# Optimization experiments

Hardware: AMD Instinct MI355X
Metric: run time of the kernel (lower is better)

Reference implementation:

```python
import math
import jax, jax.numpy as jnp
from jax import lax

D_MODEL = 1024
BATCH = 4
SEQ = 4096
DEPTH = 2

GRID_W = 64
CTX_LEN = 256
Q_BLOCK = 128
ROPE_THETA = 10000.0
EPS = 1e-6

A_HEADS = 8
A_KV_HEADS = 2
A_GROUP = A_HEADS // A_KV_HEADS
A_HEAD_DIM = 64
A_WIDTH = A_HEADS * A_HEAD_DIM

S5_CH = 512
S5_GROUP_CH = 16
S5_GROUPS = S5_CH // S5_GROUP_CH
S5_STATE = 64

C_HEADS = 8
C_NOPE = 64
C_ROPE = 32
C_VDIM = 64
C_Q_RANK = 768
C_KV_RANK = 256
C_QK_DIM = C_NOPE + C_ROPE
C_WIDTH = C_HEADS * C_VDIM

D_FF = 4 * D_MODEL
N_BRANCH = 3
N_MOD = 6
DEEPNORM_ALPHA = (2.0 * DEPTH) ** 0.25
DEEPNORM_BETA = (8.0 * DEPTH) ** -0.25

OFF_AK = 0
OFF_AV = OFF_AK + A_KV_HEADS * A_HEAD_DIM
OFF_CKV = OFF_AV + A_KV_HEADS * A_HEAD_DIM
OFF_CKR = OFF_CKV + C_KV_RANK
OFF_U = OFF_CKR + C_ROPE
N_STATE_COLS = OFF_U + S5_CH
OFF_AQ = N_STATE_COLS
OFF_CQ = OFF_AQ + A_WIDTH
OFF_GATE = OFF_CQ + C_Q_RANK
N_IN_COLS = OFF_GATE + N_BRANCH * D_MODEL


def layer_norm(x, g=None, b=None):
    x32 = x.astype(jnp.float32)
    mu = jnp.mean(x32, axis=-1, keepdims=True)
    var = jnp.mean(jnp.square(x32 - mu), axis=-1, keepdims=True)
    y = (x32 - mu) * lax.rsqrt(var + EPS)
    if g is not None:
        y = y * g.astype(jnp.float32) + b.astype(jnp.float32)
    return y.astype(x.dtype)


def rms_norm(x, g):
    x32 = x.astype(jnp.float32)
    y = x32 * lax.rsqrt(jnp.mean(jnp.square(x32), axis=-1, keepdims=True) + EPS)
    return (y * g.astype(jnp.float32)).astype(x.dtype)


def modulate(x, shift, scale):
    return layer_norm(x) * (1.0 + scale) + shift


def post_norm(x, y, g, b):
    return layer_norm(DEEPNORM_ALPHA * x + y, g, b)


def axial_rope_tables(rows, dim):
    half = dim // 2
    inv = ROPE_THETA ** (-jnp.arange(0, half, 2, dtype=jnp.float32) / half)
    row = jnp.repeat(jnp.arange(rows, dtype=jnp.float32), GRID_W)
    col = jnp.tile(jnp.arange(GRID_W, dtype=jnp.float32), rows)
    ang_r = row[:, None] * inv
    ang_c = col[:, None] * inv
    ang = jnp.concatenate([ang_r, ang_r, ang_c, ang_c], axis=-1)
    return jnp.cos(ang), jnp.sin(ang)


def apply_rope(x, cos, sin):
    half = x.shape[-1] // 2
    q = half // 2

    def rot(v):
        return jnp.concatenate([-v[..., q:], v[..., :q]], axis=-1)

    xr = jnp.concatenate([rot(x[..., :half]), rot(x[..., half:])], axis=-1)
    out = x.astype(jnp.float32) * cos[:, None, :] + xr.astype(jnp.float32) * sin[:, None, :]
    return out.astype(x.dtype)


def block_attention(q, k, v, scale):
    bsz, kvh, grp, lq, dk = q.shape
    nb = lq // Q_BLOCK
    qb = jnp.moveaxis(q.reshape(bsz, kvh, grp, nb, Q_BLOCK, dk), 3, 0)

    def one_block(qblk):
        s = jnp.einsum('bhgqd,bhkd->bhgqk', qblk, k, preferred_element_type=jnp.float32) * scale
        p = jax.nn.softmax(s, axis=-1).astype(v.dtype)
        return jnp.einsum('bhgqk,bhkd->bhgqd', p, v)

    o = lax.map(one_block, qb)
    return jnp.moveaxis(o, 0, 3).reshape(bsz, kvh, grp, lq, v.shape[-1])


def gqa_kv(proj, k_gain, rope):
    bsz, L = proj.shape[:2]
    k = rms_norm(proj[..., OFF_AK:OFF_AV].reshape(bsz, L, A_KV_HEADS, A_HEAD_DIM), k_gain)
    v = proj[..., OFF_AV:OFF_CKV].reshape(bsz, L, A_KV_HEADS, A_HEAD_DIM)
    if rope is not None:
        k = apply_rope(k, *rope)
    return k.transpose(0, 2, 1, 3), v.transpose(0, 2, 1, 3)


def mla_kv(proj, kv_a_gain, w_kvb, rope):
    bsz, L = proj.shape[:2]
    c_kv = rms_norm(proj[..., OFF_CKV:OFF_CKR], kv_a_gain)
    kv = (c_kv @ w_kvb).reshape(bsz, L, C_HEADS, C_NOPE + C_VDIM)
    k_nope, v = kv[..., :C_NOPE], kv[..., C_NOPE:]
    k_rope = proj[..., OFF_CKR:OFF_U][:, :, None, :]
    if rope is not None:
        k_rope = apply_rope(k_rope, *rope)
    k = jnp.concatenate([k_nope, jnp.broadcast_to(k_rope, (bsz, L, C_HEADS, C_ROPE))], axis=-1)
    return k.transpose(0, 2, 1, 3), v.transpose(0, 2, 1, 3)


def attend_queries(proj, ka, va, kc, vc, lp, rope_a, rope_c):
    bsz, L = proj.shape[:2]
    qa = rms_norm(proj[..., OFF_AQ:OFF_CQ].reshape(bsz, L, A_HEADS, A_HEAD_DIM), lp['a_q_gain'])
    if rope_a is not None:
        qa = apply_rope(qa, *rope_a)
    qa = qa.reshape(bsz, L, A_KV_HEADS, A_GROUP, A_HEAD_DIM).transpose(0, 2, 3, 1, 4)
    oa = block_attention(qa, ka, va, A_HEAD_DIM ** -0.5)
    ya = oa.transpose(0, 3, 1, 2, 4).reshape(bsz, L, A_WIDTH)
    cq = rms_norm(proj[..., OFF_CQ:OFF_GATE], lp['c_q_a_gain'])
    qc = (cq @ lp['c_w_qb']).reshape(bsz, L, C_HEADS, C_QK_DIM)
    q_nope, q_rope = qc[..., :C_NOPE], qc[..., C_NOPE:]
    if rope_c is not None:
        q_rope = apply_rope(q_rope, *rope_c)
    qc = jnp.concatenate([q_nope, q_rope], axis=-1).transpose(0, 2, 1, 3)[:, :, None]
    oc = block_attention(qc, kc, vc, C_QK_DIM ** -0.5)
    yc = oc[:, :, 0].transpose(0, 2, 1, 3).reshape(bsz, L, C_WIDTH)
    return ya, yc


def s5_discretize(a_re, a_im, log_dt, b_re, b_im):
    f32 = jnp.float32
    a_re, a_im = a_re.astype(f32), a_im.astype(f32)
    dt = jnp.exp(log_dt.astype(f32))[:, None]
    mag = jnp.exp(a_re * dt)
    abar_r = mag * jnp.cos(a_im * dt)
    abar_i = mag * jnp.sin(a_im * dt)
    den = a_re * a_re + a_im * a_im
    nr = abar_r - 1.0
    coef_r = (nr * a_re + abar_i * a_im) / den
    coef_i = (abar_i * a_re - nr * a_im) / den
    b_re, b_im = b_re.astype(f32), b_im.astype(f32)
    bbar_r = coef_r[..., None] * b_re - coef_i[..., None] * b_im
    bbar_i = coef_r[..., None] * b_im + coef_i[..., None] * b_re
    return abar_r, abar_i, bbar_r, bbar_i


def _complex_affine_combine(earlier, later):
    a1r, a1i, b1r, b1i = earlier
    a2r, a2i, b2r, b2i = later
    return (a1r * a2r - a1i * a2i,
            a1r * a2i + a1i * a2r,
            a2r * b1r - a2i * b1i + b2r,
            a2r * b1i + a2i * b1r + b2i)


def s5_states(u, disc, x0, reverse):
    abar_r, abar_i, bbar_r, bbar_i = disc
    u32 = u.astype(jnp.float32)
    bu_r = jnp.einsum('blgc,gpc->blgp', u32, bbar_r)
    bu_i = jnp.einsum('blgc,gpc->blgp', u32, bbar_i)
    L = u.shape[1]
    ar = jnp.broadcast_to(abar_r, (1, L) + abar_r.shape)
    ai = jnp.broadcast_to(abar_i, (1, L) + abar_i.shape)
    cum_r, cum_i, s_r, s_i = lax.associative_scan(
        _complex_affine_combine, (ar, ai, bu_r, bu_i), axis=1, reverse=reverse)
    if x0 is not None:
        x0r, x0i = x0[0][:, None], x0[1][:, None]
        s_r = s_r + cum_r * x0r - cum_i * x0i
        s_i = s_i + cum_r * x0i + cum_i * x0r
    return s_r, s_i


def s5_readout(s_r, s_i, c_re, c_im):
    return (jnp.einsum('gcp,blgp->blgc', c_re.astype(jnp.float32), s_r)
            - jnp.einsum('gcp,blgp->blgc', c_im.astype(jnp.float32), s_i))


def s5_input(proj):
    return proj[..., OFF_U:N_STATE_COLS].reshape(proj.shape[0], proj.shape[1], S5_GROUPS, S5_GROUP_CH)


def s5_glu(ys, u, d, w_glu):
    y = ys + d.astype(jnp.float32).reshape(S5_GROUPS, S5_GROUP_CH) * u.astype(jnp.float32)
    y = y.reshape(u.shape[0], u.shape[1], S5_CH).astype(u.dtype)
    h = jax.nn.gelu(y) @ w_glu
    a, g = jnp.split(h, 2, axis=-1)
    return a * jax.nn.sigmoid(g)


def merge_branches(proj, ya, ys, yc, lp):
    bsz, L = proj.shape[:2]
    g = jax.nn.sigmoid(proj[..., OFF_GATE:]).reshape(bsz, L, N_BRANCH, D_MODEL)
    merged = (g[..., 0, :] * (ya @ lp['w_branch_a'])
              + g[..., 1, :] * (ys @ lp['w_branch_s5'])
              + g[..., 2, :] * (yc @ lp['w_branch_c']))
    return merged @ lp['w_out']


def squared_relu_mlp(h, w_up, w_down):
    return jnp.square(jax.nn.relu(h @ w_up)) @ w_down


def setup_inputs(seed: int = 0) -> dict:
    key = jax.random.key(seed)
    ks = iter(jax.random.split(key, 64))

    def nrm(shape, scale):
        return scale * jax.random.normal(next(ks), shape, jnp.float32)

    G, P, CH = S5_GROUPS, S5_STATE, S5_GROUP_CH
    return {
        'x': nrm((BATCH, SEQ, D_MODEL), 1.0),
        'c': nrm((BATCH, D_MODEL), 1.0),
        'ctx': nrm((BATCH, CTX_LEN, D_MODEL), 1.0),
        'c_ctx': nrm((D_MODEL,), 1.0),
        'w_mod': nrm((DEPTH, D_MODEL, N_MOD * D_MODEL), 0.5 * D_MODEL ** -0.5),
        'b_mod': nrm((DEPTH, N_MOD * D_MODEL), 0.01),
        'w_in': nrm((DEPTH, D_MODEL, N_IN_COLS), D_MODEL ** -0.5),
        'a_q_gain': 1.0 + nrm((DEPTH, A_HEAD_DIM), 0.02),
        'a_k_gain': 1.0 + nrm((DEPTH, A_HEAD_DIM), 0.02),
        'c_q_a_gain': 1.0 + nrm((DEPTH, C_Q_RANK), 0.02),
        'c_kv_a_gain': 1.0 + nrm((DEPTH, C_KV_RANK), 0.02),
        'c_w_qb': nrm((DEPTH, C_Q_RANK, C_HEADS * C_QK_DIM), C_Q_RANK ** -0.5),
        'c_w_kvb': nrm((DEPTH, C_KV_RANK, C_HEADS * (C_NOPE + C_VDIM)), C_KV_RANK ** -0.5),
        's5_a_re': -0.5 + nrm((DEPTH, 2, G, P), 0.01),
        's5_a_im': jnp.pi * jnp.arange(P, dtype=jnp.float32) + nrm((DEPTH, 2, G, P), 0.01),
        's5_log_dt': jax.random.uniform(next(ks), (DEPTH, 2, G), jnp.float32, math.log(1e-3), math.log(1e-1)),
        's5_b_re': nrm((DEPTH, 2, G, P, CH), (2.0 * CH) ** -0.5),
        's5_b_im': nrm((DEPTH, 2, G, P, CH), (2.0 * CH) ** -0.5),
        's5_c_re': nrm((DEPTH, 2, G, CH, P), P ** -0.5),
        's5_c_im': nrm((DEPTH, 2, G, CH, P), P ** -0.5),
        's5_d': nrm((DEPTH, S5_CH), 1.0),
        's5_w_glu': nrm((DEPTH, S5_CH, 2 * S5_CH), S5_CH ** -0.5),
        'w_branch_a': nrm((DEPTH, A_WIDTH, D_MODEL), A_WIDTH ** -0.5),
        'w_branch_s5': nrm((DEPTH, S5_CH, D_MODEL), S5_CH ** -0.5),
        'w_branch_c': nrm((DEPTH, C_WIDTH, D_MODEL), C_WIDTH ** -0.5),
        'w_out': nrm((DEPTH, D_MODEL, D_MODEL), DEEPNORM_BETA * D_MODEL ** -0.5),
        'ln1_g': 1.0 + nrm((DEPTH, D_MODEL), 0.02),
        'ln1_b': nrm((DEPTH, D_MODEL), 0.02),
        'w_up': nrm((DEPTH, D_MODEL, D_FF), D_MODEL ** -0.5),
# ... rest of the reference not shown
```

## Files before the change

### kernel.hip

```cpp
#include <hip/hip_runtime.h>
#include <hip/hip_cooperative_groups.h>
#include <cstdio>
#include <cstdint>
#include <cmath>

namespace cg = cooperative_groups;

#define LAS __attribute__((address_space(3)))
typedef _Float16 f16;
typedef _Float16 f16x8 __attribute__((ext_vector_type(8)));
typedef _Float16 f16x4 __attribute__((ext_vector_type(4)));
typedef float f32x4 __attribute__((ext_vector_type(4)));
typedef float f32x16 __attribute__((ext_vector_type(16)));

constexpr int D = 1024, NB = 4, SEQ = 4096, CTX = 256, NLAT = NB * SEQ, NCTX = NB * CTX, MALL = NLAT + NCTX;
constexpr int NKEY = CTX + SEQ;
constexpr int OFF_AK = 0, OFF_AV = 128, OFF_CKV = 256, OFF_CKR = 512, OFF_U = 544, OFF_AQ = 1056, OFF_CQ = 1568, OFF_GATE = 2336, N_IN = 5408;
constexpr int PLD = 2560;
constexpr int DFF = 4096;
constexpr float EPS = 1e-6f;
constexpr float ALPHA = 1.4142135623730951f;
constexpr float LOG2E = 1.4426950408889634f;
constexpr float QSCALE_A = 0.125f * LOG2E;
constexpr float QSCALE_C = 0.10206207261596575f * LOG2E;
// ... 149 lines not shown
        for (int i = C.tid; i < 1024; i += NTHREADS) {
            const int pos = i >> 4, f = i & 15;
            const float inv = powf(10000.0f, -(float)(2 * f) / 32.0f);
            const float ang = (float)pos * inv;
            ra[i] = cosf(ang); ra[1024 + i] = sinf(ang);
        }
        for (int i = C.tid; i < 512; i += NTHREADS) {
            const int pos = i >> 3, f = i & 7;
            const float inv = powf(10000.0f, -(float)(2 * f) / 16.0f);
            const float ang = (float)pos * inv;
            ra[2048 + i] = cosf(ang); ra[2048 + 512 + i] = sinf(ang);
        }
    }
}

__device__ __forceinline__ int glu_row(int n) { const int isg = n >= 512, j = n & 511; return 8 * (j >> 2) + 4 * isg + (j & 3); }
__device__ __forceinline__ void cvt_item(const float* W, int ldw, int coff, int K, int nblk, f16* WT, int mode, LAS float* scr, int item, int lane) {
    const int kb = item / nblk, nb = item % nblk, k0 = 64 * kb, n0 = 32 * nb;
#pragma unroll 8
    for (int i = 0; i < 32; ++i) { const int kk = 2 * i + (lane >> 5); scr[kk * 33 + (lane & 31)] = W[(size_t)(k0 + kk) * ldw + coff + n0 + (lane & 31)]; }
    asm volatile("s_waitcnt lgkmcnt(0)" ::: "memory");
    const int c = lane & 7;
#pragma unroll
    for (int j = 0; j < 4; ++j) {
        const int n = (lane >> 3) + 8 * j; const LAS float* s = scr + (8 * c) * 33 + n;
        f16x8 o;
#pragma unroll
        for (int e = 0; e < 8; ++e) o[e] = (f16)s[e * 33];
        const int nn = n0 + n; const int row = mode ? glu_row(nn) : nn;
        *(f16x8*)(WT + (size_t)row * K + k0 + 8 * c) = o;
    }
    asm volatile("s_waitcnt lgkmcnt(0)" ::: "memory");
}
__device__ __forceinline__ void cvt_mat(const Ctx& C, const float* src, int ldw, int coff, int K, int N, size_t dst, int mode, int& base) {
    LAS float* scr = (LAS float*)C.lds + C.wid * (64 * 33);
    const int gw = C.bid * NWAVES + C.wid, ngw = C.nblk * NWAVES;
    const int nblk = N / 32, items = (K / 64) * nblk;
    int first = gw - (base % ngw); if (first < 0) first += ngw;
    for (int it = first; it < items; it += ngw) cvt_item(src, ldw, coff, K, nblk, (f16*)(C.ws() + dst), mode, scr, it, C.lane);
    base += items;
}
__device__ __forceinline__ void phase_cvt(const Ctx& C, int l) {
    int base = 0;
    cvt_mat(C, C.in(I_WIN) + (size_t)l * D * N_IN, N_IN, 0, D, OFF_GATE, W_INA, 0, base);
    cvt_mat(C, C.in(I_WIN) + (size_t)l * D * N_IN, N_IN, OFF_GATE, D, 3072, W_GATE, 0, base);
    cvt_mat(C, C.in(I_WQB) + (size_t)l * 768 * 768, 768, 0, 768, 768, W_QB, 0, base);
    cvt_mat(C, C.in(I_WKVB) + (size_t)l * 256 * 1024, 1024, 0, 256, 1024, W_KVB, 0, base);
    cvt_mat(C, C.in(I_WGLU) + (size_t)l * 512 * 1024, 1024, 0, 512, 1024, W_GLU, 1, base);
    cvt_mat(C, C.in(I_WBA) + (size_t)l * 512 * 1024, 1024, 0, 512, 1024, W_BR, 0, base);
    cvt_mat(C, C.in(I_WBS) + (size_t)l * 512 * 1024, 1024, 0, 512, 1024, W_BR + (size_t)1024 * 512 * 2, 0, base);
    cvt_mat(C, C.in(I_WBC) + (size_t)l * 512 * 1024, 1024, 0, 512, 1024, W_BR + (size_t)2 * 1024 * 512 * 2, 0, base);
    cvt_mat(C, C.in(I_WOUT) + (size_t)l * 1024 * 1024, 1024, 0, 1024, 1024, W_OUT, 0, base);
    cvt_mat(C, C.in(I_WUP) + (size_t)l * 1024 * 4096, 4096, 0, 1024, 4096, W_UP, 0, base);
    cvt_mat(C, C.in(I_WDOWN) + (size_t)l * 4096 * 1024, 1024, 0, 4096, 1024, W_DOWN, 0, base);
    f16* pad = (f16*)(C.ws() + W_INA) + (size_t)OFF_GATE * 1024;
    const f16x8 z = {0, 0, 0, 0, 0, 0, 0, 0};
    for (int i = C.bid * NTHREADS + C.tid; i < (2560 - OFF_GATE) * 1024 / 8; i += C.nblk * NTHREADS) ((f16x8*)pad)[i] = z;
}

__device__ __forceinline__ void row_load(const float* p, int lane, f32x4 (&v)[4]) {
#pragma unroll
    for (int j = 0; j < 4; ++j) v[j] = ((const f32x4*)p)[lane + 64 * j];
}
__device__ __forceinline__ void row_ln(f32x4 (&v)[4]) {
    float s = 0.f;
#pragma unroll
    for (int j = 0; j < 4; ++j) s += (v[j][0] + v[j][1]) + (v[j][2] + v[j][3]);
    const float mean = wave_sum(s) * (1.0f / D);
    float q = 0.f;
#pragma unroll
    for (int j = 0; j < 4; ++j) { v[j] = v[j] - mean; q += (v[j][0] * v[j][0] + v[j][1] * v[j][1]) + (v[j][2] * v[j][2] + v[j][3] * v[j][3]); }
    const float rstd = 1.0f / sqrtf(wave_sum(q) * (1.0f / D) + EPS);
#pragma unroll
    for (int j = 0; j < 4; ++j) v[j] = v[j] * rstd;
}
__device__ __forceinline__ void row_modulate_store(const f32x4 (&v)[4], const float* sh, const float* sc, f16* o, int lane) {
#pragma unroll
    for (int j = 0; j < 4; ++j) {
        const f32x4 s = ((const f32x4*)sc)[lane + 64 * j], t = ((const f32x4*)sh)[lane + 64 * j];
        const f32x4 y = v[j] * (s + 1.0f) + t;
        ((f16x4*)o)[lane + 64 * j] = pack4(y);
    }
}
__device__ __forceinline__ void phase_p1(const Ctx& C, int l) {
    f16* H = (f16*)(C.ws() + A_H);
    for (int r = C.bid * NWAVES + C.wid; r < MALL; r += C.nblk * NWAVES) {
        const RowInfo ri = row_info(r);
        f32x4 v[4]; row_load(C.xsrc(l, r), C.lane, v); row_ln(v);
        row_modulate_store(v, C.mod(l, ri.mrow, 0), C.mod(l, ri.mrow, 1), H + (size_t)r * D, C.lane);
    }
// ... 282 lines not shown
        for (int a = 0; a < 2; ++a) ap[a] = A + (size_t)(m0 + a * 16 + fr) * lda + fq * 8;
#pragma unroll
        for (int g = 0; g < 2; ++g)
#pragma unroll
            for (int n = 0; n < 2; ++n) bp[g][n] = Bt + (size_t)(n0 + g * 32 + 8 * (fr >> 2) + 4 * n + (fr & 3)) * ldb + fq * 8;
        for (int k0 = 0; k0 < K; k0 += 32) {
            f16x8 av[2], bv[2][2];
#pragma unroll
            for (int a = 0; a < 2; ++a) av[a] = *(const f16x8*)(ap[a] + k0);
#pragma unroll
            for (int g = 0; g < 2; ++g)
#pragma unroll
                for (int n = 0; n < 2; ++n) bv[g][n] = *(const f16x8*)(bp[g][n] + k0);
#pragma unroll
            for (int a = 0; a < 2; ++a)
#pragma unroll
                for (int g = 0; g < 2; ++g)
#pragma unroll
                    for (int n = 0; n < 2; ++n) acc[a][g][n] = __builtin_amdgcn_mfma_f32_16x16x32_f16(bv[g][n], av[a], acc[a][g][n], 0, 0, 0);
        }
#pragma unroll
        for (int a = 0; a < 2; ++a)
#pragma unroll
            for (int g = 0; g < 2; ++g) E(m0 + a * 16 + fr, n0 + g * 32 + 8 * fq, acc[a][g][0], acc[a][g][1]);
    }
}

template <class F>
__device__ __forceinline__ void gemm_pg8(const Ctx& C, const f16* A, int lda, const f16* Bt, int ldb, int M, int N, int K, const F& f) {
    pg8::Gemm g{A, Bt, M, N, K, lda, ldb}; pg8::StaticOrder S; S.init(M, N, C.nblk, C.bid);
    pg8::EpiFn<F> E{f};
    pg8::gemm_phase<pg8::EpiFn<F>, pg8::StaticOrder, true, true>(C.lds, g, S, E, C.tid);
}
struct EpiStore { f16* O; int ldo;
    __device__ __forceinline__ void operator()(int row, int col, f32x4 lo, f32x4 hi) const { *(f16x8*)(O + (size_t)row * ldo + col) = pack8(lo, hi); } };
struct EpiKvUp { f16* KC; f16* VC;
    __device__ __forceinline__ void operator()(int row, int col, f32x4 lo, f32x4 hi) const {
        const RowInfo ri = row_info(row); const int h = col >> 7, w = col & 127;
        if (w < 64) *(f16x8*)(KC + ((size_t)(ri.b * 8 + h) * NKEY + ri.pos) * 96 + w) = pack8(lo, hi);
        else *(f16x8*)(VC + ((size_t)(ri.b * 8 + h) * NKEY + ri.pos) * 64 + (w - 64)) = pack8(lo, hi);
    } };
struct EpiQUp { f16* QC; const float* ropeC;
    __device__ __forceinline__ void operator()(int row, int col, f32x4 lo, f32x4 hi) const {
        const RowInfo ri = row_info(row); const int h = col / 96, w = col - h * 96;
        if (w >= 64) {
            f32x4 plo, phi;
#pragma unroll
            for (int e = 0; e < 4; ++e) { plo[e] = __shfl_xor(lo[e], 16); phi[e] = __shfl_xor(hi[e], 16); }
            if (ri.lat) {
                const int j0 = w - 64, part = j0 >> 4, second = (j0 >> 3) & 1, pi = part ? (ri.t & 63) : (ri.t >> 6);
                const float* cc = ropeC + pi * 8; const float* ss = ropeC + 512 + pi * 8;
#pragma unroll
                for (int e = 0; e < 4; ++e) {
                    const float s0 = second ? ss[e] : -ss[e], s1 = second ? ss[4 + e] : -ss[4 + e];
                    lo[e] = lo[e] * cc[e] + plo[e] * s0; hi[e] = hi[e] * cc[4 + e] + phi[e] * s1; }
            }
        }
        lo = lo * QSCALE_C; hi = hi * QSCALE_C;
        f16* dst = ri.lat ? QC + ((size_t)(ri.b * 8 + h) * SEQ + ri.t) * 96 + w : QC + (size_t)NB * 8 * SEQ * 96 + ((size_t)(ri.b * 8 + h) * CTX + ri.t) * 96 + w;
        *(f16x8*)dst = pack8(lo, hi);
    } };
struct EpiGlu { f16* YS;
    __device__ __forceinline__ void operator()(int row, int col, f32x4 lo, f32x4 hi) const {
        f32x4 o;
#pragma unroll
        for (int e = 0; e < 4; ++e) o[e] = lo[e] * sigmoidf_(hi[e]);
// ... 275 lines not shown
            BbR[i] = cr * br - ci * bi; BbI[i] = cr * bi + ci * br;
            CR[i] = C.in(I_SCRE)[gi * 1024 + i]; CI[i] = C.in(I_SCIM)[gi * 1024 + i];
        }
        __syncthreads();
        f16* Et = (f16*)(C.ws() + T_E) + (size_t)u * 16 * 16 * 128; f16* Mt = (f16*)(C.ws() + T_M) + (size_t)u * 128 * 256; f16* Kt = (f16*)(C.ws() + T_K) + (size_t)u * 17 * 256;
        for (int i = C.tid; i < 16384; i += NTHREADS) {
            { const int t = i >> 10, c = (i >> 6) & 15, p = i & 63, k = dir == 0 ? t + 1 : 16 - t;
              const float cr = CR[c * 64 + p], ci = CI[c * 64 + p], ar = ApR[k * 64 + p], ai = ApI[k * 64 + p];
              Et[(size_t)(t * 16 + c) * 128 + p] = (f16)((cr * ar - ci * ai) * S5SC); Et[(size_t)(t * 16 + c) * 128 + 64 + p] = (f16)(-(cr * ai + ci * ar) * S5SC); }
            { const int p = i >> 8, sx = (i >> 4) & 15, c = i & 15, k = dir == 0 ? 15 - sx : sx;
              const float ar = ApR[k * 64 + p], ai = ApI[k * 64 + p], br = BbR[p * 16 + c], bi = BbI[p * 16 + c];
              Mt[(size_t)p * 256 + sx * 16 + c] = (f16)((ar * br - ai * bi) * S5SC); Mt[(size_t)(64 + p) * 256 + sx * 16 + c] = (f16)((ar * bi + ai * br) * S5SC); }
        }
        for (int i = C.tid; i < 17 * 256; i += NTHREADS) {
            const int tau = (i >> 8) - 1, c = (i >> 4) & 15, cp = i & 15; float acc = 0.f;
            if (tau >= 0) {
#pragma unroll 8
                for (int p = 0; p < 64; ++p) {
                    const float cr = CR[c * 64 + p], ci = CI[c * 64 + p], ar = ApR[tau * 64 + p], ai = ApI[tau * 64 + p];
                    acc += (cr * ar - ci * ai) * BbR[p * 16 + cp] - (cr * ai + ci * ar) * BbI[p * 16 + cp]; }
            }
            Kt[i] = (f16)(acc * S5SC);
        }
    }
}
__device__ __forceinline__ void phase_s5a(const Ctx& C) {
    const f16* U = (const f16*)(C.ws() + A_U); float* S = (float*)(C.ws() + A_S5S);
    const int r32 = C.lane & 31, hi = C.lane >> 5;
    for (int u = C.bid * NWAVES + C.wid; u < 64 * 34; u += C.nblk * NWAVES) {
        const int dirg = u / 34, nb = u - dirg * 34, g = dirg & 31;
        const int q = nb * 32 + r32, b = q / 272, n = q - b * 272;
        const f16* up = U + (size_t)chunk_row0(q) * 512 + g * 16 + 8 * hi;
        const f16* mp = (const f16*)(C.ws() + T_M) + (size_t)dirg * 128 * 256 + r32 * 256 + 8 * hi;
        f32x16 acc[4] = {};
#pragma unroll 4
        for (int sx = 0; sx < 16; ++sx) {
            const f16x8 bf = *(const f16x8*)(up + sx * 512);
#pragma unroll
            for (int mb = 0; mb < 4; ++mb) { const f16x8 af = *(const f16x8*)(mp + mb * 32 * 256 + sx * 16); acc[mb] = __builtin_amdgcn_mfma_f32_32x32x16_f16(af, bf, acc[mb], 0, 0, 0); }
        }
        float* sp = S + ((size_t)(dirg * 4 + b) * 128) * 272 + n;
#pragma unroll
        for (int mb = 0; mb < 4; ++mb)
#pragma unroll
            for (int r = 0; r < 16; ++r) sp[(size_t)(mb * 32 + fa::crow(r, hi)) * 272] = acc[mb][r] * S5ISC;
    }
}
__device__ __forceinline__ void phase_s5b(const Ctx& C, int l) {
    const float* S = (const float*)(C.ws() + A_S5S); f16* X = (f16*)(C.ws() + A_S5X);
    for (int idx = C.bid * NTHREADS + C.tid; idx < 64 * 4 * 64; idx += C.nblk * NTHREADS) {
        const int p = idx & 63, db = idx >> 6, dirg = db >> 2, b = db & 3, dir = dirg >> 5, g = dirg & 31; const size_t gi = (size_t)(l * 2 + dir) * 32 + g;
        const float are = C.in(I_SARE)[gi * 64 + p], aim = C.in(I_SAIM)[gi * 64 + p], dt = expf(C.in(I_SLDT)[gi]);
        const float mag = expf(are * dt * 16.0f), ang = (aim * dt) * 16.0f, ar = mag * cosf(ang), ai = mag * sinf(ang);
        const float* sr = S + ((size_t)db * 128 + p) * 272; const float* si = sr + 64 * 272;
        f16* xo = X + ((size_t)dirg * 1088 + b * 272) * 128 + p;
        float xr = 0.f, xi = 0.f;
#pragma unroll 1
        for (int seg = 0; seg < 2; ++seg) {
            const int start = seg ? 16 : 0, len = seg ? 256 : 16;
#pragma unroll 2
            for (int gq = 0; gq < len / 4; ++gq) {
                const int base = dir == 0 ? start + 4 * gq : start + len - 4 - 4 * gq;
                const f32x4 r4 = *(const f32x4*)(sr + base), i4 = *(const f32x4*)(si + base);
#pragma unroll
                for (int e = 0; e < 4; ++e) {
                    const int ee = dir == 0 ? e : 3 - e, n = base + ee;
                    xo[(size_t)n * 128] = (f16)xr; xo[(size_t)n * 128 + 64] = (f16)xi;
                    const float sre = dir == 0 ? r4[e] : r4[3 - e], sim = dir == 0 ? i4[e] : i4[3 - e];
                    const float nxr = ar * xr - ai * xi + sre, nxi = ar * xi + ai * xr + sim; xr = nxr; xi = nxi;
                }
            }
        }
    }
}
__device__ __forceinline__ void phase_s5c(const Ctx& C, int l) {
    const f16* U = (const f16*)(C.ws() + A_U); const f16* X = (const f16*)(C.ws() + A_S5X); f16* G = (f16*)(C.ws() + A_G);
    const int r32 = C.lane & 31, hi = C.lane >> 5, t0 = 2 * C.wid, trow = t0 + (r32 >> 4), crw = r32 & 15;
    const int nnb = l == 0 ? 34 : 32;
    for (int u = C.bid; u < 32 * nnb; u += C.nblk) {
        const int g = u & 31, nb = u >> 5, idx = nb * 32 + r32;
        const int q = l == 0 ? idx : (idx >> 8) * 272 + 16 + (idx & 255);
        const int row0 = chunk_row0(q);
        const f16* up = U + (size_t)row0 * 512 + g * 16 + 8 * hi;
        f32x16 acc = {};
#pragma unroll
        for (int dir = 0; dir < 2; ++dir) {
            const int dirg = dir * 32 + g;
            const f16* Kt = (const f16*)(C.ws() + T_K) + (size_t)dirg * 17 * 256 + crw * 16 + 8 * hi;
            const f16* Et = (const f16*)(C.ws() + T_E) + (size_t)dirg * 16 * 16 * 128 + (size_t)(trow * 16 + crw) * 128 + 8 * hi;
            const f16* xp = X + ((size_t)dirg * 1088 + q) * 128 + 8 * hi;
            const int s_lo = dir == 0 ? 0 : t0, s_hi = dir == 0 ? t0 + 1 : 15;
            for (int sx = s_lo; sx <= s_hi; ++sx) {
                const int tau = dir == 0 ? trow - sx : sx - trow;
                const f16x8 af = *(const f16x8*)(Kt + (tau + 1) * 256), bf = *(const f16x8*)(up + sx * 512);
                acc = __builtin_amdgcn_mfma_f32_32x32x16_f16(af, bf, acc, 0, 0, 0);
            }
#pragma unroll
            for (int kk = 0; kk < 8; ++kk) {
                const f16x8 af = *(const f16x8*)(Et + kk * 16), bf = *(const f16x8*)(xp + kk * 16);
                acc = __builtin_amdgcn_mfma_f32_32x32x16_f16(af, bf, acc, 0, 0, 0);
            }
        }
#pragma unroll
        for (int tl = 0; tl < 2; ++tl)
#pragma unroll
            for (int gp = 0; gp < 2; ++gp) {
                const size_t off = (size_t)(row0 + t0 + tl) * 512 + g * 16 + 4 * hi + 8 * gp;
                const f16x4 u4 = *(const f16x4*)(U + off); const f32x4 d4 = *(const f32x4*)(C.in(I_SD) + l * 512 + g * 16 + 4 * hi + 8 * gp);
                f32x4 y;
#pragma unroll
                for (int e = 0; e < 4; ++e) y[e] = gelu_tanh(acc[8 * tl + 4 * gp + e] * S5ISC + d4[e] * (float)u4[e]);
                *(f16x4*)(G + off) = pack4(y);
            }
    }
}

__device__ __forceinline__ void phase_s5_naive(const Ctx& C, int l) {
    const f16* U = (const f16*)(C.ws() + A_U); float* YSF = (float*)(C.ws() + A_YSF);
    LAS float* cst = (LAS float*)C.lds + C.wid * (16 * 128 + 4 * 128);
    LAS float* sst = cst + 16 * 128;
    const int lane = C.lane;
    for (int u = C.bid * NWAVES + C.wid; u < NB * 32; u += C.nblk * NWAVES) {
        const int b = u >> 5, g = u & 31;
        for (int dir = 0; dir < 2; ++dir) {
            const size_t gi = ((size_t)(l * 2 + dir) * 32 + g);
            const float are = C.in(I_SARE)[gi * 64 + lane], aim = C.in(I_SAIM)[gi * 64 + lane];
            const float dt = expf(C.in(I_SLDT)[gi]);
            const float mag = expf(are * dt), th = aim * dt;
            const float abr = mag * cosf(th), abi = mag * sinf(th);
            const float den = are * are + aim * aim, nr = abr - 1.0f;
            const float cr = (nr * are + abi * aim) / den, ci = (abi * are - nr * aim) / den;
            float bbr[16], bbi[16];
#pragma unroll
            for (int c = 0; c < 16; ++c) {
                const float br = C.in(I_SBRE)[(gi * 64 + lane) * 16 + c], bi = C.in(I_SBIM)[(gi * 64 + lane) * 16 + c];
                bbr[c] = cr * br - ci * bi; bbi[c] = cr * bi + ci * br; }
#pragma unroll
            for (int c = 0; c < 16; ++c) { cst[c * 128 + lane] = C.in(I_SCRE)[(gi * 16 + c) * 64 + lane]; cst[c * 128 + 64 + lane] = C.in(I_SCIM)[(gi * 16 + c) * 64 + lane]; }
            asm volatile("s_waitcnt lgkmcnt(0)" ::: "memory");
            float xr = 0.f, xi = 0.f;
            const int tk = lane >> 4, cc = lane & 15;
            const float dcoef = C.in(I_SD)[l * 512 + g * 16 + cc];
            for (int i0 = 0; i0 < NKEY; i0 += 4) {
                int rows[4];
// ... 88 lines not shown
        unsigned* bar = b.bar;
        __builtin_amdgcn_s_waitcnt(0);
        unsigned nloc = b.st[0], nx = b.st[1];
        if (nloc == 0u) { xcd_barrier_complete(bar, b.x, nloc, nx); b.st[0] = nloc; b.st[1] = nx; }
        const unsigned old = xb_add(&bar[XB_XSUB(b.x)], 1u);
        const unsigned gen = old / nloc;
        if (old + 1u == (gen + 1u) * nloc) {
            __builtin_amdgcn_fence(__ATOMIC_RELEASE, "agent");
            asm volatile("s_waitcnt vmcnt(0)" ::: "memory");
            const unsigned og = xb_add(&bar[XB_TOP], 1u);
            const unsigned tg = og / nx;
            if (og + 1u == (tg + 1u) * nx) xb_add(&bar[XB_TOPGEN], 1u);
            else XB_SPIN(xb_ld(&bar[XB_TOPGEN]) == tg, bar);
            __builtin_amdgcn_fence(__ATOMIC_ACQUIRE, "agent");
            xb_add(&bar[XB_XGEN(b.x)], 1u);
            asm volatile("s_waitcnt vmcnt(0)" ::: "memory");
        } else {
            XB_SPIN(xb_ld(&bar[XB_XGEN(b.x)]) == gen, bar);
            __builtin_amdgcn_fence(__ATOMIC_ACQUIRE, "agent");
            asm volatile("s_waitcnt vmcnt(0)" ::: "memory");
        }
    }
    __syncthreads();
}

struct Env { XcdBarrier bar; int wid; };
#define GSYNC() do { const Ctx Cb = make_ctx(env.wid); xcd_barrier(env.bar, Cb.tid == 0); } while (0)
constexpr int MISC_OFF = LDS_BYTES - 256;
constexpr int CW_BAR = 4096;
#define CTX() const Ctx C = make_ctx(env.wid); unsigned char* ws = C.ws()
template <int l>
__device__ __forceinline__ void layer_body(const Env& env) {
        const int mrows = l == 0 ? MALL : NLAT;
        { CTX(); (void)ws; phase_s5tab(C, l); __syncthreads(); phase_cvt(C, l); phase_p1(C, l); }
        GSYNC();
        if (l == 0) { CTX(); EpiStore E{(f16*)(ws + A_PROJ), PLD};
          gemm_pg8(C, (const f16*)(ws + A_H), D, (const f16*)(ws + W_INA), D, MALL, 2560, D, E); }
        else {
          { CTX(); EpiStore E{(f16*)(ws + A_PROJ), PLD}; gemm_pg8(C, (const f16*)(ws + A_H), D, (const f16*)(ws + W_INA), D, NLAT, 2560, D, E); }
          { CTX(); EpiStore E{(f16*)(ws + A_PROJ) + (size_t)NLAT * PLD, PLD};
            gemm_pg8(C, (const f16*)(ws + A_H) + (size_t)NLAT * D, D, (const f16*)(ws + W_INA), D, NCTX, 1280, D, E); }
        }
        GSYNC();
        { CTX(); (void)ws; phase_p3(C, l); }
        GSYNC();
        { CTX(); EpiKvUp E1{(f16*)(ws + A_KC), (f16*)(ws + A_VC)};
          gemm_pg8(C, (const f16*)(ws + A_PROJ) + OFF_CKV, PLD, (const f16*)(ws + W_KVB), 256, MALL, 1024, 256, E1); }
        { CTX(); EpiQUp E2{(f16*)(ws + A_QC), (const float*)(ws + WS_ROPE) + 2048};
          gemm_pg8(C, (const f16*)(ws + A_PROJ) + OFF_CQ, PLD, (const f16*)(ws + W_QB), 768, mrows, 768, 768, E2); }
        GSYNC();
        { CTX(); (void)ws; phase_s5a(C); }
        { CTX(); (void)ws; phase_attn_flash(C, l); }
        GSYNC();
        { CTX(); (void)ws; phase_s5b(C, l); }
        GSYNC();
        { CTX(); (void)ws; phase_s5c(C, l); }
        GSYNC();
        { CTX(); EpiGlu E{(f16*)(ws + A_YS)};
          gemm_pg8(C, (const f16*)(ws + A_G), 512, (const f16*)(ws + W_GLU), 512, mrows, 1024, 512, E); }
        { CTX(); (void)ws; phase_hre(C, l, mrows); }
        GSYNC();
#pragma unroll
        for (int br = 0; br < 3; ++br) {
            { CTX(); EpiGate Eg{(f16*)(ws + A_GATE)};
              gemm_pg8(C, (const f16*)(ws + A_H), D, (const f16*)(ws + W_GATE) + (size_t)br * 1024 * 1024, D, mrows, 1024, D, Eg); }
            { CTX(); const f16* Y = (const f16*)(ws + (br == 0 ? A_YA : br == 1 ? A_YS : A_YC));
              EpiBranch Eb{(const f16*)(ws + A_GATE), (f16*)(ws + A_MERGED), br == 0};
              gemm_pg8(C, Y, 512, (const f16*)(ws + W_BR) + (size_t)br * 1024 * 512, 512, mrows, 1024, 512, Eb); }
        }
        GSYNC();
        { CTX(); EpiWout E{&C, l}; gemm_pg8(C, (const f16*)(ws + A_MERGED), D, (const f16*)(ws + W_OUT), D, mrows, 1024, D, E); }
        GSYNC();
        { CTX(); (void)ws; phase_p10(C, l, mrows); }
        GSYNC();
        { CTX(); EpiUp E{(f16*)(ws + A_HID)}; gemm_pg8(C, (const f16*)(ws + A_H), D, (const f16*)(ws + W_UP), D, mrows, DFF, D, E); }
        GSYNC();
        { CTX(); EpiDown E{&C, l}; gemm_pg8(C, (const f16*)(ws + A_HID), DFF, (const f16*)(ws + W_DOWN), DFF, mrows, 1024, DFF, E); }
        GSYNC();
        { CTX(); (void)ws; phase_p13(C, l, mrows); }
        if (l == 0) GSYNC();
}
__global__ void __launch_bounds__(NTHREADS, 2) fwd_all(Args args) {
    cg::grid_group grid = cg::this_grid();
    extern __shared__ __attribute__((aligned(16))) unsigned char lds_raw[];
    volatile LAS unsigned* MISC = (volatile LAS unsigned*)((LAS unsigned char*)lds_raw + MISC_OFF);
    if (threadIdx.x < 64) MISC[threadIdx.x] = 0u;
    __syncthreads();
    Env env; env.wid = __builtin_amdgcn_readfirstlane(threadIdx.x >> 6);
    env.bar = xcd_barrier_post((unsigned*)(args.ws + WS_CTL) + CW_BAR, MISC + 8);
    { CTX(); (void)ws; phase_setup(C); }
    asm volatile("s_waitcnt vmcnt(0)" ::: "memory");
    grid.sync();
    __builtin_amdgcn_fence(__ATOMIC_ACQUIRE, "agent");
    asm volatile("s_waitcnt vmcnt(0)" ::: "memory");
    layer_body<0>(env);
    layer_body<1>(env);
}

extern "C" void kernel_launch(void* const* d_in, const int* in_sizes, int n_in, void* d_out, int out_size, void* d_ws, size_t ws_size, hipStream_t stream) {
    static int grid_blocks = 0;
    if (grid_blocks == 0) {
        if (n_in != 32 || out_size != NLAT * D || ws_size < WS_NEED) { fprintf(stderr, "kernel_launch: unexpected shapes n_in %d out %d ws %zu (need %zu)\n", n_in, out_size, ws_size, (size_t)WS_NEED); grid_blocks = -1; return; }
        int dev = 0, cus = 0, per_cu = 0;
        hipGetDevice(&dev);
        hipDeviceGetAttribute(&cus, hipDeviceAttributeMultiprocessorCount, dev);
        if (hipFuncSetAttribute((const void*)fwd_all, hipFuncAttributeMaxDynamicSharedMemorySize, LDS_BYTES) != hipSuccess) { fprintf(stderr, "kernel_launch: hipFuncSetAttribute failed\n"); grid_blocks = -1; return; }
        hipOccupancyMaxActiveBlocksPerMultiprocessor(&per_cu, (const void*)fwd_all, NTHREADS, LDS_BYTES);
        if (per_cu < 1) { fprintf(stderr, "kernel_launch: occupancy query says %d blocks per CU\n", per_cu); grid_blocks = -1; return; }
        grid_blocks = cus;
    }
// ... 10 lines not shown
```

Measured before the change: 3.427 ms.

## Split context rows into split-K small GEMM, restructure S5 phases, overlap weight conversion

Several changes land together. Most GEMMs now run the 16384 latent rows through the main tiled path, and the 1024 context rows go through a new split-K small GEMM that reduces partial sums across waves in LDS. The S5 table build and weight conversion are split across disjoint block groups so they run at the same time. The S5 scan now loads 16 steps ahead per lane, one wave per item, and S5c stages K tables in LDS and hoists its operand loads. The hre phase also moves before a grid sync so it runs concurrently with S5c, and the layer-1 input projection now always covers all rows, which adds work for the context rows.

```diff
diff --git a/kernel.hip b/kernel.hip
--- a/kernel.hip
+++ b/kernel.hip
@@ -205,30 +205,30 @@
     }
     asm volatile("s_waitcnt lgkmcnt(0)" ::: "memory");
 }
-__device__ __forceinline__ void cvt_mat(const Ctx& C, const float* src, int ldw, int coff, int K, int N, size_t dst, int mode, int& base) {
+__device__ __forceinline__ void cvt_mat(const Ctx& C, const float* src, int ldw, int coff, int K, int N, size_t dst, int mode, int& base, int b0) {
     LAS float* scr = (LAS float*)C.lds + C.wid * (64 * 33);
-    const int gw = C.bid * NWAVES + C.wid, ngw = C.nblk * NWAVES;
+    const int gw = (C.bid - b0) * NWAVES + C.wid, ngw = (C.nblk - b0) * NWAVES;
     const int nblk = N / 32, items = (K / 64) * nblk;
     int first = gw - (base % ngw); if (first < 0) first += ngw;
     for (int it = first; it < items; it += ngw) cvt_item(src, ldw, coff, K, nblk, (f16*)(C.ws() + dst), mode, scr, it, C.lane);
     base += items;
 }
-__device__ __forceinline__ void phase_cvt(const Ctx& C, int l) {
+__device__ __forceinline__ void phase_cvt(const Ctx& C, int l, int b0) {
     int base = 0;
-    cvt_mat(C, C.in(I_WIN) + (size_t)l * D * N_IN, N_IN, 0, D, OFF_GATE, W_INA, 0, base);
-    cvt_mat(C, C.in(I_WIN) + (size_t)l * D * N_IN, N_IN, OFF_GATE, D, 3072, W_GATE, 0, base);
-    cvt_mat(C, C.in(I_WQB) + (size_t)l * 768 * 768, 768, 0, 768, 768, W_QB, 0, base);
-    cvt_mat(C, C.in(I_WKVB) + (size_t)l * 256 * 1024, 1024, 0, 256, 1024, W_KVB, 0, base);
-    cvt_mat(C, C.in(I_WGLU) + (size_t)l * 512 * 1024, 1024, 0, 512, 1024, W_GLU, 1, base);
-    cvt_mat(C, C.in(I_WBA) + (size_t)l * 512 * 1024, 1024, 0, 512, 1024, W_BR, 0, base);
-    cvt_mat(C, C.in(I_WBS) + (size_t)l * 512 * 1024, 1024, 0, 512, 1024, W_BR + (size_t)1024 * 512 * 2, 0, base);
-    cvt_mat(C, C.in(I_WBC) + (size_t)l * 512 * 1024, 1024, 0, 512, 1024, W_BR + (size_t)2 * 1024 * 512 * 2, 0, base);
-    cvt_mat(C, C.in(I_WOUT) + (size_t)l * 1024 * 1024, 1024, 0, 1024, 1024, W_OUT, 0, base);
-    cvt_mat(C, C.in(I_WUP) + (size_t)l * 1024 * 4096, 4096, 0, 1024, 4096, W_UP, 0, base);
-    cvt_mat(C, C.in(I_WDOWN) + (size_t)l * 4096 * 1024, 1024, 0, 4096, 1024, W_DOWN, 0, base);
+    cvt_mat(C, C.in(I_WIN) + (size_t)l * D * N_IN, N_IN, 0, D, OFF_GATE, W_INA, 0, base, b0);
+    cvt_mat(C, C.in(I_WIN) + (size_t)l * D * N_IN, N_IN, OFF_GATE, D, 3072, W_GATE, 0, base, b0);
+    cvt_mat(C, C.in(I_WQB) + (size_t)l * 768 * 768, 768, 0, 768, 768, W_QB, 0, base, b0);
+    cvt_mat(C, C.in(I_WKVB) + (size_t)l * 256 * 1024, 1024, 0, 256, 1024, W_KVB, 0, base, b0);
+    cvt_mat(C, C.in(I_WGLU) + (size_t)l * 512 * 1024, 1024, 0, 512, 1024, W_GLU, 1, base, b0);
+    cvt_mat(C, C.in(I_WBA) + (size_t)l * 512 * 1024, 1024, 0, 512, 1024, W_BR, 0, base, b0);
+    cvt_mat(C, C.in(I_WBS) + (size_t)l * 512 * 1024, 1024, 0, 512, 1024, W_BR + (size_t)1024 * 512 * 2, 0, base, b0);
+    cvt_mat(C, C.in(I_WBC) + (size_t)l * 512 * 1024, 1024, 0, 512, 1024, W_BR + (size_t)2 * 1024 * 512 * 2, 0, base, b0);
+    cvt_mat(C, C.in(I_WOUT) + (size_t)l * 1024 * 1024, 1024, 0, 1024, 1024, W_OUT, 0, base, b0);
+    cvt_mat(C, C.in(I_WUP) + (size_t)l * 1024 * 4096, 4096, 0, 1024, 4096, W_UP, 0, base, b0);
+    cvt_mat(C, C.in(I_WDOWN) + (size_t)l * 4096 * 1024, 1024, 0, 4096, 1024, W_DOWN, 0, base, b0);
     f16* pad = (f16*)(C.ws() + W_INA) + (size_t)OFF_GATE * 1024;
     const f16x8 z = {0, 0, 0, 0, 0, 0, 0, 0};
-    for (int i = C.bid * NTHREADS + C.tid; i < (2560 - OFF_GATE) * 1024 / 8; i += C.nblk * NTHREADS) ((f16x8*)pad)[i] = z;
+    for (int i = (C.bid - b0) * NTHREADS + C.tid; i < (2560 - OFF_GATE) * 1024 / 8; i += (C.nblk - b0) * NTHREADS) ((f16x8*)pad)[i] = z;
 }
 
 __device__ __forceinline__ void row_load(const float* p, int lane, f32x4 (&v)[4]) {
@@ -577,6 +577,53 @@
     pg8::EpiFn<F> E{f};
     pg8::gemm_phase<pg8::EpiFn<F>, pg8::StaticOrder, true, true>(C.lds, g, S, E, C.tid);
 }
+template <class F>
+__device__ __forceinline__ void gemm_small(const Ctx& C, const f16* A, int lda, const f16* Bt, int ldb, int row0, int N, int K, const F& f) {
+    constexpr int PST = 68;
+    LAS float* part = (LAS float*)C.lds;
+    const int fr = C.lane & 15, fq = C.lane >> 4;
+    const int tilesN = N / 64, ntiles = 16 * tilesN, kw = K / 8;
+    for (int tile = C.bid; tile < ntiles; tile += C.nblk) {
+        const int tm = tile / tilesN, tn = tile - tm * tilesN, m0 = tm * 64, n0 = tn * 64;
+        f32x4 acc[4][4];
+#pragma unroll
+        for (int a = 0; a < 4; ++a)
+#pragma unroll
+            for (int b = 0; b < 4; ++b) acc[a][b] = (f32x4){0.f, 0.f, 0.f, 0.f};
+        const f16* ap = A + (size_t)(m0 + fr) * lda + C.wid * kw + fq * 8;
+        const f16* bp = Bt + (size_t)(n0 + fr) * ldb + C.wid * kw + fq * 8;
+#pragma unroll 2
+        for (int k0 = 0; k0 < kw; k0 += 32) {
+            f16x8 av[4], bv[4];
+#pragma unroll
+            for (int a = 0; a < 4; ++a) av[a] = *(const f16x8*)(ap + (size_t)(a * 16) * lda + k0);
+#pragma unroll
+            for (int b = 0; b < 4; ++b) bv[b] = *(const f16x8*)(bp + (size_t)(b * 16) * ldb + k0);
+#pragma unroll
+            for (int a = 0; a < 4; ++a)
+#pragma unroll
+                for (int b = 0; b < 4; ++b) acc[a][b] = __builtin_amdgcn_mfma_f32_16x16x32_f16(bv[b], av[a], acc[a][b], 0, 0, 0);
+        }
+        __syncthreads();
+        LAS float* pw = part + (size_t)C.wid * 64 * PST;
+#pragma unroll
+        for (int a = 0; a < 4; ++a)
+#pragma unroll
+            for (int b = 0; b < 4; ++b) *(LAS f32x4*)(pw + (a * 16 + fr) * PST + b * 16 + 4 * fq) = acc[a][b];
+        __syncthreads();
+        const int rl = 8 * C.wid + (C.lane & 7), c8 = ((C.lane >> 4) & 1) | (((C.lane >> 5) & 1) << 1) | (((C.lane >> 3) & 1) << 2);
+        f32x4 lo = (f32x4){0.f, 0.f, 0.f, 0.f}, hi = lo;
+#pragma unroll
+        for (int w = 0; w < 8; ++w) { const LAS float* pr = part + ((size_t)w * 64 + rl) * PST + 8 * c8; lo = lo + *(const LAS f32x4*)pr; hi = hi + *(const LAS f32x4*)(pr + 4); }
+        f(row0 + m0 + rl, n0 + 8 * c8, lo, hi);
+    }
+    __syncthreads();
+}
+template <class F>
+__device__ __forceinline__ void gemm_rows(const Ctx& C, const f16* A, int lda, const f16* Bt, int ldb, int mrows, int N, int K, const F& f) {
+    gemm_pg8(C, A, lda, Bt, ldb, NLAT, N, K, f);
+    if (mrows > NLAT) gemm_small(C, A + (size_t)NLAT * lda, lda, Bt, ldb, NLAT, N, K, f);
+}
 struct EpiStore { f16* O; int ldo;
     __device__ __forceinline__ void operator()(int row, int col, f32x4 lo, f32x4 hi) const { *(f16x8*)(O + (size_t)row * ldo + col) = pack8(lo, hi); } };
 struct EpiKvUp { f16* KC; f16* VC;
@@ -918,44 +965,54 @@
         const int q = nb * 32 + r32, b = q / 272, n = q - b * 272;
         const f16* up = U + (size_t)chunk_row0(q) * 512 + g * 16 + 8 * hi;
         const f16* mp = (const f16*)(C.ws() + T_M) + (size_t)dirg * 128 * 256 + r32 * 256 + 8 * hi;
-        f32x16 acc[4] = {};
-#pragma unroll 4
-        for (int sx = 0; sx < 16; ++sx) {
-            const f16x8 bf = *(const f16x8*)(up + sx * 512);
-#pragma unroll
-            for (int mb = 0; mb < 4; ++mb) { const f16x8 af = *(const f16x8*)(mp + mb * 32 * 256 + sx * 16); acc[mb] = __builtin_amdgcn_mfma_f32_32x32x16_f16(af, bf, acc[mb], 0, 0, 0); }
-        }
+        f16x8 uf[16];
+#pragma unroll
+        for (int sx = 0; sx < 16; ++sx) uf[sx] = *(const f16x8*)(up + sx * 512);
         float* sp = S + ((size_t)(dirg * 4 + b) * 128) * 272 + n;
 #pragma unroll
-        for (int mb = 0; mb < 4; ++mb)
-#pragma unroll
-            for (int r = 0; r < 16; ++r) sp[(size_t)(mb * 32 + fa::crow(r, hi)) * 272] = acc[mb][r] * S5ISC;
+        for (int mb = 0; mb < 4; ++mb) {
+            f16x8 af[16];
+#pragma unroll
+            for (int sx = 0; sx < 16; ++sx) af[sx] = *(const f16x8*)(mp + mb * 32 * 256 + sx * 16);
+            f32x16 acc = {};
+#pragma unroll
+            for (int sx = 0; sx < 16; ++sx) acc = __builtin_amdgcn_mfma_f32_32x32x16_f16(af[sx], uf[sx], acc, 0, 0, 0);
+#pragma unroll
+            for (int r = 0; r < 16; ++r) sp[(size_t)(mb * 32 + fa::crow(r, hi)) * 272] = acc[r] * S5ISC;
+        }
     }
 }
 __device__ __forceinline__ void phase_s5b(const Ctx& C, int l) {
     const float* S = (const float*)(C.ws() + A_S5S); f16* X = (f16*)(C.ws() + A_S5X);
-    for (int idx = C.bid * NTHREADS + C.tid; idx < 64 * 4 * 64; idx += C.nblk * NTHREADS) {
-        const int p = idx & 63, db = idx >> 6, dirg = db >> 2, b = db & 3, dir = dirg >> 5, g = dirg & 31; const size_t gi = (size_t)(l * 2 + dir) * 32 + g;
+    for (int item = C.wid * C.nblk + C.bid; item < 256; item += C.nblk * NWAVES) {
+        const int p = C.lane, db = item, dirg = db >> 2, b = db & 3, dir = dirg >> 5, g = dirg & 31; const size_t gi = (size_t)(l * 2 + dir) * 32 + g;
         const float are = C.in(I_SARE)[gi * 64 + p], aim = C.in(I_SAIM)[gi * 64 + p], dt = expf(C.in(I_SLDT)[gi]);
         const float mag = expf(are * dt * 16.0f), ang = (aim * dt) * 16.0f, ar = mag * cosf(ang), ai = mag * sinf(ang);
         const float* sr = S + ((size_t)db * 128 + p) * 272; const float* si = sr + 64 * 272;
         f16* xo = X + ((size_t)dirg * 1088 + b * 272) * 128 + p;
         float xr = 0.f, xi = 0.f;
+        f32x4 cr[4], ci[4], nr[4], ni[4];
+        int base = 0;
+#pragma unroll
+        for (int j = 0; j < 4; ++j) { cr[j] = *(const f32x4*)(sr + base + 4 * j); ci[j] = *(const f32x4*)(si + base + 4 * j); }
 #pragma unroll 1
-        for (int seg = 0; seg < 2; ++seg) {
-            const int start = seg ? 16 : 0, len = seg ? 256 : 16;
-#pragma unroll 2
-            for (int gq = 0; gq < len / 4; ++gq) {
-                const int base = dir == 0 ? start + 4 * gq : start + len - 4 - 4 * gq;
-                const f32x4 r4 = *(const f32x4*)(sr + base), i4 = *(const f32x4*)(si + base);
-#pragma unroll
-                for (int e = 0; e < 4; ++e) {
-                    const int ee = dir == 0 ? e : 3 - e, n = base + ee;
-                    xo[(size_t)n * 128] = (f16)xr; xo[(size_t)n * 128 + 64] = (f16)xi;
-                    const float sre = dir == 0 ? r4[e] : r4[3 - e], sim = dir == 0 ? i4[e] : i4[3 - e];
-                    const float nxr = ar * xr - ai * xi + sre, nxi = ar * xi + ai * xr + sim; xr = nxr; xi = nxi;
-                }
+        for (int k = 0; k < 17; ++k) {
+            const int nbase = dir == 0 ? 16 * (k + 1) : 272 - 16 * (k + 1);
+            if (k < 16) {
+#pragma unroll
+                for (int j = 0; j < 4; ++j) { nr[j] = *(const f32x4*)(sr + nbase + 4 * j); ni[j] = *(const f32x4*)(si + nbase + 4 * j); }
             }
+#pragma unroll
+            for (int e = 0; e < 16; ++e) {
+                const int ef = e, eb = 15 - e;
+                const float sre = dir == 0 ? cr[ef >> 2][ef & 3] : cr[eb >> 2][eb & 3], sim = dir == 0 ? ci[ef >> 2][ef & 3] : ci[eb >> 2][eb & 3];
+                const int n = base + (dir == 0 ? ef : eb);
+                xo[(size_t)n * 128] = (f16)xr; xo[(size_t)n * 128 + 64] = (f16)xi;
+                const float nxr = ar * xr - ai * xi + sre, nxi = ar * xi + ai * xr + sim; xr = nxr; xi = nxi;
+            }
+#pragma unroll
+            for (int j = 0; j < 4; ++j) { cr[j] = nr[j]; ci[j] = ni[j]; }
+            base = nbase;
         }
     }
 }
@@ -963,39 +1020,57 @@
     const f16* U = (const f16*)(C.ws() + A_U); const f16* X = (const f16*)(C.ws() + A_S5X); f16* G = (f16*)(C.ws() + A_G);
     const int r32 = C.lane & 31, hi = C.lane >> 5, t0 = 2 * C.wid, trow = t0 + (r32 >> 4), crw = r32 & 15;
     const int nnb = l == 0 ? 34 : 32;
+    LAS f16* Kl = (LAS f16*)C.lds;
+    int cur_g = -1; f16x8 ef[2][8];
     for (int u = C.bid; u < 32 * nnb; u += C.nblk) {
         const int g = u & 31, nb = u >> 5, idx = nb * 32 + r32;
         const int q = l == 0 ? idx : (idx >> 8) * 272 + 16 + (idx & 255);
         const int row0 = chunk_row0(q);
         const f16* up = U + (size_t)row0 * 512 + g * 16 + 8 * hi;
+        f16x8 uf[16], xf[2][8]; f16x4 u4[2][2];
+#pragma unroll
+        for (int sx = 0; sx < 16; ++sx) uf[sx] = *(const f16x8*)(up + sx * 512);
+#pragma unroll
+        for (int dir = 0; dir < 2; ++dir)
+#pragma unroll
+            for (int kk = 0; kk < 8; ++kk) xf[dir][kk] = *(const f16x8*)(X + ((size_t)(dir * 32 + g) * 1088 + q) * 128 + kk * 16 + 8 * hi);
+#pragma unroll
+        for (int tl = 0; tl < 2; ++tl)
+#pragma unroll
+            for (int gp = 0; gp < 2; ++gp) u4[tl][gp] = *(const f16x4*)(U + (size_t)(row0 + t0 + tl) * 512 + g * 16 + 4 * hi + 8 * gp);
+        if (g != cur_g) {
+            __syncthreads();
+            for (int i = C.tid; i < 2 * 17 * 256 / 8; i += NTHREADS) {
+                const int dir = i / (17 * 32), j = i - dir * (17 * 32);
+                *(LAS f16x8*)(Kl + (size_t)i * 8) = *(const f16x8*)((const f16*)(C.ws() + T_K) + (size_t)(dir * 32 + g) * 17 * 256 + j * 8);
+            }
+#pragma unroll
+            for (int dir = 0; dir < 2; ++dir)
+#pragma unroll
+                for (int kk = 0; kk < 8; ++kk) ef[dir][kk] = *(const f16x8*)((const f16*)(C.ws() + T_E) + (size_t)(dir * 32 + g) * 16 * 16 * 128 + (size_t)(trow * 16 + crw) * 128 + kk * 16 + 8 * hi);
+            __syncthreads();
+            cur_g = g;
+        }
         f32x16 acc = {};
-#pragma unroll
-        for (int dir = 0; dir < 2; ++dir) {
-            const int dirg = dir * 32 + g;
-            const f16* Kt = (const f16*)(C.ws() + T_K) + (size_t)dirg * 17 * 256 + crw * 16 + 8 * hi;
-            const f16* Et = (const f16*)(C.ws() + T_E) + (size_t)dirg * 16 * 16 * 128 + (size_t)(trow * 16 + crw) * 128 + 8 * hi;
-            const f16* xp = X + ((size_t)dirg * 1088 + q) * 128 + 8 * hi;
-            const int s_lo = dir == 0 ? 0 : t0, s_hi = dir == 0 ? t0 + 1 : 15;
-            for (int sx = s_lo; sx <= s_hi; ++sx) {
-                const int tau = dir == 0 ? trow - sx : sx - trow;
-                const f16x8 af = *(const f16x8*)(Kt + (tau + 1) * 256), bf = *(const f16x8*)(up + sx * 512);
-                acc = __builtin_amdgcn_mfma_f32_32x32x16_f16(af, bf, acc, 0, 0, 0);
-            }
-#pragma unroll
-            for (int kk = 0; kk < 8; ++kk) {
-                const f16x8 af = *(const f16x8*)(Et + kk * 16), bf = *(const f16x8*)(xp + kk * 16);
-                acc = __builtin_amdgcn_mfma_f32_32x32x16_f16(af, bf, acc, 0, 0, 0);
-            }
-        }
+        const LAS f16* kb = Kl + crw * 16 + 8 * hi;
+#pragma unroll
+        for (int sx = 0; sx < 16; ++sx) {
+            if (sx <= t0 + 1) { const f16x8 af = *(const LAS f16x8*)(kb + (trow - sx + 1) * 256); acc = __builtin_amdgcn_mfma_f32_32x32x16_f16(af, uf[sx], acc, 0, 0, 0); }
+            if (sx >= t0) { const f16x8 af = *(const LAS f16x8*)(kb + (17 + sx - trow + 1) * 256); acc = __builtin_amdgcn_mfma_f32_32x32x16_f16(af, uf[sx], acc, 0, 0, 0); }
+        }
+#pragma unroll
+        for (int dir = 0; dir < 2; ++dir)
+#pragma unroll
+            for (int kk = 0; kk < 8; ++kk) acc = __builtin_amdgcn_mfma_f32_32x32x16_f16(ef[dir][kk], xf[dir][kk], acc, 0, 0, 0);
 #pragma unroll
         for (int tl = 0; tl < 2; ++tl)
 #pragma unroll
             for (int gp = 0; gp < 2; ++gp) {
                 const size_t off = (size_t)(row0 + t0 + tl) * 512 + g * 16 + 4 * hi + 8 * gp;
-                const f16x4 u4 = *(const f16x4*)(U + off); const f32x4 d4 = *(const f32x4*)(C.in(I_SD) + l * 512 + g * 16 + 4 * hi + 8 * gp);
+                const f32x4 d4 = *(const f32x4*)(C.in(I_SD) + l * 512 + g * 16 + 4 * hi + 8 * gp);
                 f32x4 y;
 #pragma unroll
-                for (int e = 0; e < 4; ++e) y[e] = gelu_tanh(acc[8 * tl + 4 * gp + e] * S5ISC + d4[e] * (float)u4[e]);
+                for (int e = 0; e < 4; ++e) y[e] = gelu_tanh(acc[8 * tl + 4 * gp + e] * S5ISC + d4[e] * (float)u4[tl][gp][e]);
                 *(f16x4*)(G + off) = pack4(y);
             }
     }
@@ -1150,20 +1225,15 @@
 template <int l>
 __device__ __forceinline__ void layer_body(const Env& env) {
         const int mrows = l == 0 ? MALL : NLAT;
-        { CTX(); (void)ws; phase_s5tab(C, l); __syncthreads(); phase_cvt(C, l); phase_p1(C, l); }
+        { CTX(); (void)ws; if (C.nblk > 128) { if (C.bid < 64) phase_s5tab(C, l); else phase_cvt(C, l, 64); } else { phase_s5tab(C, l); __syncthreads(); phase_cvt(C, l, 0); } phase_p1(C, l); }
         GSYNC();
-        if (l == 0) { CTX(); EpiStore E{(f16*)(ws + A_PROJ), PLD};
+        { CTX(); EpiStore E{(f16*)(ws + A_PROJ), PLD};
           gemm_pg8(C, (const f16*)(ws + A_H), D, (const f16*)(ws + W_INA), D, MALL, 2560, D, E); }
-        else {
-          { CTX(); EpiStore E{(f16*)(ws + A_PROJ), PLD}; gemm_pg8(C, (const f16*)(ws + A_H), D, (const f16*)(ws + W_INA), D, NLAT, 2560, D, E); }
-          { CTX(); EpiStore E{(f16*)(ws + A_PROJ) + (size_t)NLAT * PLD, PLD};
-            gemm_pg8(C, (const f16*)(ws + A_H) + (size_t)NLAT * D, D, (const f16*)(ws + W_INA), D, NCTX, 1280, D, E); }
-        }
         GSYNC();
         { CTX(); (void)ws; phase_p3(C, l); }
         GSYNC();
         { CTX(); EpiKvUp E1{(f16*)(ws + A_KC), (f16*)(ws + A_VC)};
-          gemm_pg8(C, (const f16*)(ws + A_PROJ) + OFF_CKV, PLD, (const f16*)(ws + W_KVB), 256, MALL, 1024, 256, E1); }
+          gemm_rows(C, (const f16*)(ws + A_PROJ) + OFF_CKV, PLD, (const f16*)(ws + W_KVB), 256, MALL, 1024, 256, E1); }
         { CTX(); EpiQUp E2{(f16*)(ws + A_QC), (const float*)(ws + WS_ROPE) + 2048};
           gemm_pg8(C, (const f16*)(ws + A_PROJ) + OFF_CQ, PLD, (const f16*)(ws + W_QB), 768, mrows, 768, 768, E2); }
         GSYNC();
@@ -1173,27 +1243,27 @@
         { CTX(); (void)ws; phase_s5b(C, l); }
         GSYNC();
         { CTX(); (void)ws; phase_s5c(C, l); }
+        { CTX(); (void)ws; phase_hre(C, l, mrows); }
         GSYNC();
         { CTX(); EpiGlu E{(f16*)(ws + A_YS)};
-          gemm_pg8(C, (const f16*)(ws + A_G), 512, (const f16*)(ws + W_GLU), 512, mrows, 1024, 512, E); }
-        { CTX(); (void)ws; phase_hre(C, l, mrows); }
+          gemm_rows(C, (const f16*)(ws + A_G), 512, (const f16*)(ws + W_GLU), 512, mrows, 1024, 512, E); }
         GSYNC();
 #pragma unroll
         for (int br = 0; br < 3; ++br) {
             { CTX(); EpiGate Eg{(f16*)(ws + A_GATE)};
-              gemm_pg8(C, (const f16*)(ws + A_H), D, (const f16*)(ws + W_GATE) + (size_t)br * 1024 * 1024, D, mrows, 1024, D, Eg); }
+              gemm_rows(C, (const f16*)(ws + A_H), D, (const f16*)(ws + W_GATE) + (size_t)br * 1024 * 1024, D, mrows, 1024, D, Eg); }
             { CTX(); const f16* Y = (const f16*)(ws + (br == 0 ? A_YA : br == 1 ? A_YS : A_YC));
               EpiBranch Eb{(const f16*)(ws + A_GATE), (f16*)(ws + A_MERGED), br == 0};
-              gemm_pg8(C, Y, 512, (const f16*)(ws + W_BR) + (size_t)br * 1024 * 512, 512, mrows, 1024, 512, Eb); }
+              gemm_rows(C, Y, 512, (const f16*)(ws + W_BR) + (size_t)br * 1024 * 512, 512, mrows, 1024, 512, Eb); }
         }
         GSYNC();
-        { CTX(); EpiWout E{&C, l}; gemm_pg8(C, (const f16*)(ws + A_MERGED), D, (const f16*)(ws + W_OUT), D, mrows, 1024, D, E); }
+        { CTX(); EpiWout E{&C, l}; gemm_rows(C, (const f16*)(ws + A_MERGED), D, (const f16*)(ws + W_OUT), D, mrows, 1024, D, E); }
         GSYNC();
         { CTX(); (void)ws; phase_p10(C, l, mrows); }
         GSYNC();
-        { CTX(); EpiUp E{(f16*)(ws + A_HID)}; gemm_pg8(C, (const f16*)(ws + A_H), D, (const f16*)(ws + W_UP), D, mrows, DFF, D, E); }
+        { CTX(); EpiUp E{(f16*)(ws + A_HID)}; gemm_rows(C, (const f16*)(ws + A_H), D, (const f16*)(ws + W_UP), D, mrows, DFF, D, E); }
         GSYNC();
-        { CTX(); EpiDown E{&C, l}; gemm_pg8(C, (const f16*)(ws + A_HID), DFF, (const f16*)(ws + W_DOWN), DFF, mrows, 1024, DFF, E); }
+        { CTX(); EpiDown E{&C, l}; gemm_rows(C, (const f16*)(ws + A_HID), DFF, (const f16*)(ws + W_DOWN), DFF, mrows, 1024, DFF, E); }
         GSYNC();
         { CTX(); (void)ws; phase_p13(C, l, mrows); }
         if (l == 0) GSYNC();
```

Result: faster. 3.187 ms (-7.0%).
